# Kernel tuning notes

Hardware: AMD Instinct MI355X
Metric: run time of the kernel (lower is better)

The kernel has to match this reference:

```python
"""Hybrid decoder trunk: DEPTH layers, each with parallel head groups (S5 diagonal SSM + causal multi-scale pooling).

Per layer (pre-RMSNorm on every sub-layer, plain residual adds):
  h = x + 0.5 * SwiGLU_1(norm(x))                                  # macaron half-step FFN (before mixing)
  z = norm(h) @ W_in                                               # one combined input projection (D -> D)
  z_ssm = z[..., :512]  -> S5 (32 groups x 16 ch, 64-dim complex state each), Re(C s) + D u, GLU
  z_pool = z[..., 512:] -> 4 groups x 128 ch, trailing means over 2/4/8/16 positions minus token,
                           per-group linear map, per-channel scale
  h = h + concat(ssm_out, pool_out) @ W_out                        # one output projection
  h = h + 0.5 * SwiGLU_2(norm(h))                                  # macaron half-step FFN (after mixing)
  h = h + sigmoid(norm(h) @ W_gate) * (p[i] @ W_ple)               # gated per-layer input embedding
Output: final RMSNorm.

Inputs: x (BATCH, SEQ, D_MODEL) f32, p (DEPTH, BATCH, SEQ, 256) f32, per-layer weights stacked on a
leading DEPTH axis. Output: (BATCH, SEQ, D_MODEL).
"""
import math
import jax, jax.numpy as jnp
from jax import lax

D_MODEL = 1024
BATCH = 16
SEQ = 4096
DEPTH = 4

PLE_DIM = 256
D_FF = 2816
MIX_WIDTH = D_MODEL
SSM_WIDTH = MIX_WIDTH // 2
POOL_WIDTH = MIX_WIDTH - SSM_WIDTH
SSM_GROUP_CH = 16
SSM_GROUPS = SSM_WIDTH // SSM_GROUP_CH
SSM_STATE = 64
POOL_WINDOWS = (2, 4, 8, 16)
POOL_GROUP_CH = POOL_WIDTH // len(POOL_WINDOWS)
EPS = 1e-6
DT_MIN = 1e-3
DT_MAX = 1e-1


def rms_norm(x, g):
    x32 = x.astype(jnp.float32)
    y = x32 * lax.rsqrt(jnp.mean(x32 * x32, axis=-1, keepdims=True) + EPS)
    return (y * g.astype(jnp.float32)).astype(x.dtype)


def swiglu(x, wi, wo):
    gu = x @ wi
    g, u = jnp.split(gu, 2, axis=-1)
    return (jax.nn.silu(g) * u) @ wo


def _ssm_combine(e1, e2):
    a1, b1 = e1
    a2, b2 = e2
    return a1 * a2, a2 * b1 + b2


def s5_mixer(u, lam_re, lam_im, log_dt, b_re, b_im, c_re, c_im, d_skip, w_glu):
    """u: (B, L, SSM_WIDTH). Groups of 16 channels drive one 64-dim complex diagonal state (MIMO)."""
    bsz, seq, _ = u.shape
    f32 = jnp.float32
    u32 = u.astype(f32)
    ug = u32.reshape(bsz, seq, SSM_GROUPS, SSM_GROUP_CH)
    lam = lax.complex(lam_re.astype(f32), lam_im.astype(f32))
    dt = jnp.exp(log_dt.astype(f32))[:, None]
    lam_bar = jnp.exp(lam * dt)
    b = lax.complex(b_re.astype(f32), b_im.astype(f32))
    b_bar = ((lam_bar - 1.0) / lam)[..., None] * b
    bu = jnp.einsum('blgh,gph->blgp', ug.astype(jnp.complex64), b_bar)
    a = jnp.broadcast_to(lam_bar[None, None], (1, seq, SSM_GROUPS, SSM_STATE))
    _, states = lax.associative_scan(_ssm_combine, (a, bu), axis=1)
    c = lax.complex(c_re.astype(f32), c_im.astype(f32))
    y = jnp.real(jnp.einsum('blgp,ghp->blgh', states, c)).reshape(bsz, seq, SSM_WIDTH)
    y = y + d_skip.astype(f32) * u32
    y = jax.nn.gelu(y)
    y = y * jax.nn.sigmoid(y @ w_glu.astype(f32))
    return y.astype(u.dtype)


def pool_mixer(u, w_pool, scale):
    """u: (B, L, POOL_WIDTH). Causal trailing mean per group (window 2/4/8/16) minus token."""
    bsz, seq, _ = u.shape
    u32 = u.astype(jnp.float32)
    cs = lax.cumsum(u32, axis=1)
    count = jnp.arange(1, seq + 1, dtype=jnp.float32)[:, None]
    outs = []
    for gi, win in enumerate(POOL_WINDOWS):
        sl = slice(gi * POOL_GROUP_CH, (gi + 1) * POOL_GROUP_CH)
        cg = cs[..., sl]
        prev = jnp.pad(cg, ((0, 0), (win, 0), (0, 0)))[:, :seq]
        mean = (cg - prev) / jnp.minimum(count, float(win))
        outs.append((mean - u32[..., sl]) @ w_pool[gi].astype(jnp.float32))
    y = jnp.concatenate(outs, axis=-1) * scale.astype(jnp.float32)
    return y.astype(u.dtype)


def setup_inputs(seed: int = 0) -> dict:
    key = jax.random.key(seed)
    ks = jax.random.split(key, 32)
    f32 = jnp.float32
    nrm = lambda k, shape, s: jax.random.normal(k, shape, f32) * s
    n_idx = jnp.arange(SSM_STATE, dtype=f32)
    lam_re = -0.5 + nrm(ks[0], (DEPTH, SSM_GROUPS, SSM_STATE), 0.01)
    lam_im = math.pi * n_idx[None, None, :] + nrm(ks[1], (DEPTH, SSM_GROUPS, SSM_STATE), 0.01)
    log_dt = jax.random.uniform(ks[2], (DEPTH, SSM_GROUPS), f32, math.log(DT_MIN), math.log(DT_MAX))
    return {
        "x": nrm(ks[3], (BATCH, SEQ, D_MODEL), 1.0),
        "p": nrm(ks[4], (DEPTH, BATCH, SEQ, PLE_DIM), 1.0),
        "ffn1_norm": 1.0 + nrm(ks[5], (DEPTH, D_MODEL), 0.02),
        "ffn1_wi": nrm(ks[6], (DEPTH, D_MODEL, 2 * D_FF), D_MODEL ** -0.5),
        "ffn1_wo": nrm(ks[7], (DEPTH, D_FF, D_MODEL), D_FF ** -0.5),
        "mix_norm": 1.0 + nrm(ks[8], (DEPTH, D_MODEL), 0.02),
        "w_in": nrm(ks[9], (DEPTH, D_MODEL, MIX_WIDTH), D_MODEL ** -0.5),
        "ssm_lambda_re": lam_re,
        "ssm_lambda_im": lam_im,
        "ssm_log_dt": log_dt,
        "ssm_b_re": nrm(ks[10], (DEPTH, SSM_GROUPS, SSM_STATE, SSM_GROUP_CH), (2.0 * SSM_GROUP_CH) ** -0.5),
        "ssm_b_im": nrm(ks[11], (DEPTH, SSM_GROUPS, SSM_STATE, SSM_GROUP_CH), (2.0 * SSM_GROUP_CH) ** -0.5),
        "ssm_c_re": nrm(ks[12], (DEPTH, SSM_GROUPS, SSM_GROUP_CH, SSM_STATE), (2.0 * SSM_STATE) ** -0.5),
        "ssm_c_im": nrm(ks[13], (DEPTH, SSM_GROUPS, SSM_GROUP_CH, SSM_STATE), (2.0 * SSM_STATE) ** -0.5),
        "ssm_d": nrm(ks[14], (DEPTH, SSM_WIDTH), 1.0),
        "ssm_w_glu": nrm(ks[15], (DEPTH, SSM_WIDTH, SSM_WIDTH), SSM_WIDTH ** -0.5),
        "pool_w": nrm(ks[16], (DEPTH, len(POOL_WINDOWS), POOL_GROUP_CH, POOL_GROUP_CH), POOL_GROUP_CH ** -0.5),
        "pool_scale": 1.0 + nrm(ks[17], (DEPTH, POOL_WIDTH), 0.02),
        "w_out": nrm(ks[18], (DEPTH, MIX_WIDTH, D_MODEL), MIX_WIDTH ** -0.5),
        "ffn2_norm": 1.0 + nrm(ks[19], (DEPTH, D_MODEL), 0.02),
        "ffn2_wi": nrm(ks[20], (DEPTH, D_MODEL, 2 * D_FF), D_MODEL ** -0.5),
        "ffn2_wo": nrm(ks[21], (DEPTH, D_FF, D_MODEL), D_FF ** -0.5),
        "ple_norm": 1.0 + nrm(ks[22], (DEPTH, D_MODEL), 0.02),
        "ple_w_gate": nrm(ks[23], (DEPTH, D_MODEL, D_MODEL), D_MODEL ** -0.5),
        "ple_w_proj": nrm(ks[24], (DEPTH, PLE_DIM, D_MODEL), PLE_DIM ** -0.5),
        "final_norm": 1.0 + nrm(ks[25], (D_MODEL,), 0.02),
    }


def reference(x, p, ffn1_norm, ffn1_wi, ffn1_wo, mix_norm, w_in,
              ssm_lambda_re, ssm_lambda_im, ssm_log_dt, ssm_b_re, ssm_b_im, ssm_c_re, ssm_c_im,
              ssm_d, ssm_w_glu, pool_w, pool_scale, w_out,
              ffn2_norm, ffn2_wi, ffn2_wo, ple_norm, ple_w_gate, ple_w_proj, final_norm):
    h = x
    for i in range(DEPTH):
        h = h + 0.5 * swiglu(rms_norm(h, ffn1_norm[i]), ffn1_wi[i], ffn1_wo[i])
        z = rms_norm(h, mix_norm[i]) @ w_in[i]
        y_ssm = s5_mixer(z[..., :SSM_WIDTH], ssm_lambda_re[i], ssm_lambda_im[i], ssm_log_dt[i],
                         ssm_b_re[i], ssm_b_im[i], ssm_c_re[i], ssm_c_im[i], ssm_d[i], ssm_w_glu[i])
        y_pool = pool_mixer(z[..., SSM_WIDTH:], pool_w[i], pool_scale[i])
        h = h + jnp.concatenate([y_ssm, y_pool], axis=-1) @ w_out[i]
        h = h + 0.5 * swiglu(rms_norm(h, ffn2_norm[i]), ffn2_wi[i], ffn2_wo[i])
        gate = jax.nn.sigmoid((rms_norm(h, ple_norm[i]) @ ple_w_gate[i]).astype(jnp.float32))
        h = h + (gate * (p[i] @ ple_w_proj[i]).astype(jnp.float32)).astype(h.dtype)
    return rms_norm(h, final_norm)
```

## Files before the change

kernel.hip:

```cpp
#include <hip/hip_runtime.h>
#include <hip/hip_cooperative_groups.h>
#include <cstdio>
namespace cg = cooperative_groups;

#define LAS __attribute__((address_space(3)))
typedef unsigned short bf16_t;
typedef short bf16x8 __attribute__((ext_vector_type(8)));
typedef float f32x4 __attribute__((ext_vector_type(4)));
typedef float f32x2 __attribute__((ext_vector_type(2)));
typedef unsigned u32x4 __attribute__((ext_vector_type(4)));
typedef unsigned u32x2 __attribute__((ext_vector_type(2)));

constexpr int TT = 65536;
constexpr int SEQ = 4096;
constexpr int DM = 1024;
constexpr int FF = 2816;
constexpr int NLAYER = 4;
constexpr int NTHREADS = 512;
constexpr int STAGE_LDS = 131072;
constexpr int RS_LDS = 24576;
constexpr int LDS_BYTES = STAGE_LDS + RS_LDS;

constexpr size_t WS_HB0 = 0;
constexpr size_t WS_HB1 = 134217728ull;
// ... 126 lines not shown
        __builtin_amdgcn_global_load_lds((const GAS unsigned*)(_gb + _vo), (LAS unsigned*)(lds + (bufoff) + ldsw + _i * 8192), 16, 0, 0); } } while (0)
#define PG8_LDA(dst, b, h) do { _Pragma("unroll") for (int m = 0; m < 4; ++m) _Pragma("unroll") for (int k = 0; k < 2; ++k) dst[m][k] = *(const LAS bf16x8*)(lds + PG8_SA(b, h) + aoff + m * 2048 + k * 1024); } while (0)
#define PG8_LDB(dst, b, h) do { _Pragma("unroll") for (int n = 0; n < 2; ++n) _Pragma("unroll") for (int k = 0; k < 2; ++k) dst[n][k] = *(const LAS bf16x8*)(lds + PG8_SB(b, h) + boff + n * 2048 + k * 1024); } while (0)
#define PG8_MMA(ai, bj, At, Bt) do { __builtin_amdgcn_s_setprio(1); _Pragma("unroll") for (int m = 0; m < 4; ++m) _Pragma("unroll") for (int n = 0; n < 2; ++n) _Pragma("unroll") for (int k = 0; k < 2; ++k) \
        acc[ai][bj][m][n] = __builtin_amdgcn_mfma_f32_16x16x32_bf16(Bt[n][k], At[m][k], acc[ai][bj][m][n], 0, 0, 0); __builtin_amdgcn_s_setprio(0); } while (0)
#define PG8_WAIT_V(n) asm volatile("s_waitcnt vmcnt(" #n ")" ::: "memory")
#define PG8_WAIT_L(n) asm volatile("s_waitcnt lgkmcnt(" #n ")" ::: "memory")
#define PG8_BAR __builtin_amdgcn_s_barrier()
#define PG8_SCHED __builtin_amdgcn_sched_barrier(0)
    Unit cur, nxt; int ui = 0;
    if (!S.next(0, cur)) return;
    f32x4 acc[2][2][4][2];
#pragma unroll
    for (int a = 0; a < 2; ++a)
#pragma unroll
        for (int b = 0; b < 2; ++b)
#pragma unroll
            for (int m = 0; m < 4; ++m)
#pragma unroll
                for (int n = 0; n < 2; ++n) acc[a][b][m][n] = (f32x4){0.f, 0.f, 0.f, 0.f};
    bf16x8 At[4][2], B0[2][2], B1[2][2];
    const char* cA = (const char*)g.A + (size_t)cur.pm * tstep; const char* cB = (const char*)g.Bt + (size_t)cur.pn * tstep;
    PG8_STAGE(PG8_SB(0, 0), cB, voffB); PG8_STAGE(PG8_SA(0, 0), cA, voffA); PG8_STAGE(PG8_SB(0, 1), cB + hstep, voffB); PG8_STAGE(PG8_SA(0, 1), cA + hstep, voffA);
    if (wr == 1) PG8_BAR;
    PG8_WAIT_V(4); PG8_BAR;
    PG8_STAGE(PG8_SB(1, 0), cB + kstep, voffB); PG8_STAGE(PG8_SA(1, 0), cA + kstep, voffA); PG8_STAGE(PG8_SB(1, 1), cB + hstep + kstep, voffB);
    PG8_WAIT_V(6); PG8_BAR;
    for (;;) {
        const bool has_next = S.next(ui + 1, nxt);
        const char* nA = has_next ? (const char*)g.A + (size_t)nxt.pm * tstep : cA; const char* nB = has_next ? (const char*)g.Bt + (size_t)nxt.pn * tstep : cB;
#pragma nounroll
        for (int t = 0; t < nt; t += 2) {
            const bool last = (t == nt - 2);
            const char* a1 = cA + (size_t)(t + 1) * kstep;
            const char* a2 = last ? nA : cA + (size_t)(t + 2) * kstep; const char* b2 = last ? nB : cB + (size_t)(t + 2) * kstep;
            const char* a3 = a2 + kstep; const char* b3 = b2 + kstep;
            PG8_LDB(B0, 0, 0); PG8_SCHED; PG8_LDA(At, 0, 0); PG8_STAGE(PG8_SA(1, 1), a1 + hstep, voffA);
            PG8_WAIT_L(8); PG8_BAR; PG8_WAIT_L(0); PG8_MMA(0, 0, At, B0); PG8_BAR; PG8_SCHED;
            PG8_LDB(B1, 0, 1); PG8_STAGE(PG8_SB(0, 0), b2, voffB);
            PG8_BAR; PG8_WAIT_L(0); PG8_MMA(0, 1, At, B1); PG8_BAR;
            PG8_LDA(At, 0, 1); PG8_STAGE(PG8_SA(0, 0), a2, voffA);
            PG8_BAR; PG8_WAIT_L(0); PG8_MMA(1, 0, At, B0); PG8_BAR; PG8_SCHED;
            PG8_STAGE(PG8_SB(0, 1), b2 + hstep, voffB);
            PG8_WAIT_V(6); PG8_BAR; PG8_MMA(1, 1, At, B1); PG8_BAR;
            PG8_LDB(B0, 1, 0); PG8_SCHED; PG8_LDA(At, 1, 0); PG8_STAGE(PG8_SA(0, 1), a2 + hstep, voffA);
            PG8_WAIT_L(8); PG8_BAR; PG8_WAIT_L(0); PG8_MMA(0, 0, At, B0); PG8_BAR; PG8_SCHED;
            PG8_LDB(B1, 1, 1); PG8_STAGE(PG8_SB(1, 0), b3, voffB);
            PG8_BAR; PG8_WAIT_L(0); PG8_MMA(0, 1, At, B1); PG8_BAR;
            PG8_LDA(At, 1, 1); PG8_STAGE(PG8_SA(1, 0), a3, voffA);
            PG8_BAR; PG8_WAIT_L(0); PG8_MMA(1, 0, At, B0); PG8_BAR; PG8_SCHED;
            PG8_STAGE(PG8_SB(1, 1), b3 + hstep, voffB);
            PG8_WAIT_V(6); PG8_BAR; PG8_MMA(1, 1, At, B1); PG8_BAR;
        }
        E(acc, cur, ui, wr, wc, fr, fq);
        if (!has_next) break;
#pragma unroll
        for (int a = 0; a < 2; ++a)
#pragma unroll
            for (int b = 0; b < 2; ++b)
#pragma unroll
                for (int m = 0; m < 4; ++m)
#pragma unroll
                    for (int n = 0; n < 2; ++n) acc[a][b][m][n] = (f32x4){0.f, 0.f, 0.f, 0.f};
        cur = nxt; cA = nA; cB = nB; ++ui;
    }
    PG8_WAIT_V(0);
    if (wr == 0) PG8_BAR;
    PG8_BAR;
#undef PG8_SA
#undef PG8_SB
#undef PG8_STAGE
#undef PG8_LDA
#undef PG8_LDB
#undef PG8_MMA
#undef PG8_WAIT_V
#undef PG8_WAIT_L
#undef PG8_BAR
#undef PG8_SCHED
}
}
using pg8::Unit;
typedef f32x4 AccT[2][2][4][2];

struct EpiSwiGLU {
    bf16_t* O; const LAS float* rs;
    __device__ __forceinline__ void operator()(const AccT& acc, const Unit& u, int ui, int wr, int wc, int fr, int fq) const {
        const int col = u.pn * 128 + wc * 32 + 8 * fq;
#pragma unroll
        for (int ai = 0; ai < 2; ++ai)
#pragma unroll
            for (int m = 0; m < 4; ++m) {
                const int rl = ai * 128 + wr * 64 + m * 16 + fr; const float r = rs[((u.pm >> 3) & 3) * 256 + rl];
                const float nr = -1.4426950408889634f * r, r2 = r * r;
                unsigned w[4];
#pragma unroll
                for (int n = 0; n < 2; ++n)
#pragma unroll
                    for (int hlf = 0; hlf < 2; ++hlf) {
                        const f32x2 a = {acc[ai][0][m][n][2 * hlf], acc[ai][0][m][n][2 * hlf + 1]}, b = {acc[ai][1][m][n][2 * hlf], acc[ai][1][m][n][2 * hlf + 1]};
                        const f32x2 t = a * nr;
                        f32x2 d; d.x = __builtin_amdgcn_exp2f(t.x); d.y = __builtin_amdgcn_exp2f(t.y); d = d + 1.0f;
                        f32x2 q; q.x = __builtin_amdgcn_rcpf(d.x); q.y = __builtin_amdgcn_rcpf(d.y);
                        const f32x2 o = ((a * b) * r2) * q;
                        w[n * 2 + hlf] = cvt_pk_bf16(o.x, o.y);
                    }
                u32x4 wv; wv.x = w[0]; wv.y = w[1]; wv.z = w[2]; wv.w = w[3];
                *GP(u32x4, O + (size_t)(u.pm * 256 + rl) * FF + col) = wv;
            }
    }
};
template <int MODE> struct EpiH {
    const bf16_t* hin; bf16_t* hout; unsigned char* lo; float* ssp; float alpha; const bf16_t* proj; const LAS float* rs;
    template <int NM> __device__ __forceinline__ void round(const AccT& acc, const Unit& u, int ai, int m0, int wr, int wc, int fr, int fq) const {
        u32x4 hv[NM][2], pv[NM][2]; u32x2 lv[NM][2];
#pragma unroll
        for (int mm = 0; mm < NM; ++mm) {
            const int rl = ai * 128 + wr * 64 + (m0 + mm) * 16 + fr;
            const size_t off = (size_t)(u.pm * 256 + rl) * DM + u.pn * 256 + wc * 32 + 8 * fq;
#pragma unroll
            for (int bj = 0; bj < 2; ++bj) {
                hv[mm][bj] = *GP(const u32x4, hin + off + bj * 128); lv[mm][bj] = *GP(const u32x2, lo + off + bj * 128);
                if (MODE == 1) pv[mm][bj] = *GP(const u32x4, proj + off + bj * 128);
            }
        }
#pragma unroll
        for (int mm = 0; mm < NM; ++mm) {
            const int m = m0 + mm;
            const int rl = ai * 128 + wr * 64 + m * 16 + fr; const int row = u.pm * 256 + rl;
            const size_t off = (size_t)row * DM + u.pn * 256 + wc * 32 + 8 * fq;
            float r = 1.f; if (MODE == 1) r = rs[((u.pm >> 3) & 3) * 256 + rl];
            float ss = 0.f;
#pragma unroll
            for (int bj = 0; bj < 2; ++bj) {
                f32x4 d0, d1;
                if (MODE == 0) { d0 = acc[ai][bj][m][0] * alpha; d1 = acc[ai][bj][m][1] * alpha; }
                else {
                    const u32x4 p = pv[mm][bj];
                    const f32x4 a0 = acc[ai][bj][m][0] * r, a1 = acc[ai][bj][m][1] * r;
                    d0 = (f32x4){fsigmoid(a0[0]) * bflo(p.x), fsigmoid(a0[1]) * bfhi(p.x), fsigmoid(a0[2]) * bflo(p.y), fsigmoid(a0[3]) * bfhi(p.y)};
                    d1 = (f32x4){fsigmoid(a1[0]) * bflo(p.z), fsigmoid(a1[1]) * bfhi(p.z), fsigmoid(a1[2]) * bflo(p.w), fsigmoid(a1[3]) * bfhi(p.w)};
                }
                const u32x4 H = hv[mm][bj]; const u32x2 L = lv[mm][bj];
                const f32x4 o0 = ((f32x4){bflo(H.x), bfhi(H.x), bflo(H.y), bfhi(H.y)} + lo_unpack4(L.x)) + d0;
                const f32x4 o1 = ((f32x4){bflo(H.z), bfhi(H.z), bflo(H.w), bfhi(H.w)} + lo_unpack4(L.y)) + d1;
                u32x4 w; w.x = cvt_pk_bf16(o0[0], o0[1]); w.y = cvt_pk_bf16(o0[2], o0[3]); w.z = cvt_pk_bf16(o1[0], o1[1]); w.w = cvt_pk_bf16(o1[2], o1[3]);
                u32x2 wl; wl.x = lo_pack4(o0[0] - bflo(w.x), o0[1] - bfhi(w.x), o0[2] - bflo(w.y), o0[3] - bfhi(w.y));
                wl.y = lo_pack4(o1[0] - bflo(w.z), o1[1] - bfhi(w.z), o1[2] - bflo(w.w), o1[3] - bfhi(w.w));
                *GP(u32x4, hout + off + bj * 128) = w; *GP(u32x2, lo + off + bj * 128) = wl;
                ss += (o0[0] * o0[0] + o0[1] * o0[1]) + (o0[2] * o0[2] + o0[3] * o0[3]) + (o1[0] * o1[0] + o1[1] * o1[1]) + (o1[2] * o1[2] + o1[3] * o1[3]);
            }
            ss += __shfl_xor(ss, 16); ss += __shfl_xor(ss, 32);
            if (fq == 0) *GP(float, ssp + (size_t)(u.pn * 4 + wc) * TT + row) = ss;
        }
        asm volatile("" ::: "memory");
    }
    __device__ __forceinline__ void operator()(const AccT& acc, const Unit& u, int ui, int wr, int wc, int fr, int fq) const {
        if (MODE == 0) { round<4>(acc, u, 0, 0, wr, wc, fr, fq); round<4>(acc, u, 1, 0, wr, wc, fr, fq); }
        else { round<2>(acc, u, 0, 0, wr, wc, fr, fq); round<2>(acc, u, 0, 2, wr, wc, fr, fq); round<2>(acc, u, 1, 0, wr, wc, fr, fq); round<2>(acc, u, 1, 2, wr, wc, fr, fq); }
    }
};
struct EpiZ {
    bf16_t* Z; const LAS float* rs;
    __device__ __forceinline__ void operator()(const AccT& acc, const Unit& u, int ui, int wr, int wc, int fr, int fq) const {
#pragma unroll
        for (int ai = 0; ai < 2; ++ai)
#pragma unroll
            for (int m = 0; m < 4; ++m) {
                const int rl = ai * 128 + wr * 64 + m * 16 + fr; const float r = rs[((u.pm >> 3) & 3) * 256 + rl];
                bf16_t* p = Z + (size_t)(u.pm * 256 + rl) * DM + u.pn * 256 + wc * 32 + 8 * fq;
#pragma unroll
                for (int bj = 0; bj < 2; ++bj) { const f32x4 a0 = acc[ai][bj][m][0] * r, a1 = acc[ai][bj][m][1] * r;
                    u32x4 w; w.x = cvt_pk_bf16(a0[0], a0[1]); w.y = cvt_pk_bf16(a0[2], a0[3]); w.z = cvt_pk_bf16(a1[0], a1[1]); w.w = cvt_pk_bf16(a1[2], a1[3]);
                    *GP(u32x4, p + bj * 128) = w; }
            }
    }
};
struct EpiGLU {
    const bf16_t* Y; bf16_t* MIX;
    __device__ __forceinline__ void operator()(const AccT& acc, const Unit& u, int ui, int wr, int wc, int fr, int fq) const {
#pragma unroll
        for (int ai = 0; ai < 2; ++ai) {
            u32x4 yv[4][2];
#pragma unroll
            for (int m = 0; m < 4; ++m)
#pragma unroll
                for (int bj = 0; bj < 2; ++bj) yv[m][bj] = *GP(const u32x4, Y + (size_t)(u.pm * 256 + ai * 128 + wr * 64 + m * 16 + fr) * 512 + u.pn * 256 + bj * 128 + wc * 32 + 8 * fq);
#pragma unroll
            for (int m = 0; m < 4; ++m) {
                const int row = u.pm * 256 + ai * 128 + wr * 64 + m * 16 + fr;
#pragma unroll
                for (int bj = 0; bj < 2; ++bj) {
                    const int col = u.pn * 256 + bj * 128 + wc * 32 + 8 * fq;
                    const u32x4 y = yv[m][bj];
                    const f32x4 a0 = acc[ai][bj][m][0], a1 = acc[ai][bj][m][1];
                    u32x4 w;
                    w.x = cvt_pk_bf16(bflo(y.x) * fsigmoid(a0[0]), bfhi(y.x) * fsigmoid(a0[1]));
                    w.y = cvt_pk_bf16(bflo(y.y) * fsigmoid(a0[2]), bfhi(y.y) * fsigmoid(a0[3]));
                    w.z = cvt_pk_bf16(bflo(y.z) * fsigmoid(a1[0]), bfhi(y.z) * fsigmoid(a1[1]));
                    w.w = cvt_pk_bf16(bflo(y.w) * fsigmoid(a1[2]), bfhi(y.w) * fsigmoid(a1[3]));
                    *GP(u32x4, MIX + (size_t)row * DM + col) = w;
                }
            }
            asm volatile("" ::: "memory");
        }
    }
};
struct EpiProj {
    bf16_t* O;
    __device__ __forceinline__ void operator()(const AccT& acc, const Unit& u, int ui, int wr, int wc, int fr, int fq) const {
#pragma unroll
        for (int ai = 0; ai < 2; ++ai)
#pragma unroll
            for (int m = 0; m < 4; ++m) {
                const int row = u.pm * 256 + ai * 128 + wr * 64 + m * 16 + fr;
                bf16_t* p = O + (size_t)row * DM + u.pn * 256 + wc * 32 + 8 * fq;
#pragma unroll
                for (int bj = 0; bj < 2; ++bj) {
                    const f32x4 a0 = acc[ai][bj][m][0], a1 = acc[ai][bj][m][1];
                    u32x4 w; w.x = cvt_pk_bf16(a0[0], a0[1]); w.y = cvt_pk_bf16(a0[2], a0[3]); w.z = cvt_pk_bf16(a1[0], a1[1]); w.w = cvt_pk_bf16(a1[2], a1[3]);
                    *GP(u32x4, p + bj * 128) = w;
                }
            }
    }
};

__device__ __forceinline__ void build_rs(LAS float* rs, const float* ssp) {
    int tid = threadIdx.x, c = blockIdx.x; asm volatile("" : "+v"(tid), "+s"(c));
#pragma unroll
    for (int e2 = 0; e2 < 2; ++e2) {
        const int e = tid + e2 * NTHREADS, slot = e >> 8, t = e & 255;
        const int pm = 32 * (c & 7) + 8 * slot + ((c >> 3) & 7); const int row = pm * 256 + t; float sacc = 0.f;
#pragma unroll
        for (int q = 0; q < 16; ++q) sacc += *GP(const float, ssp + (size_t)q * TT + row);
        rs[slot * 256 + t] = 1.0f / sqrtf(sacc * (1.0f / 1024.0f) + 1e-6f);
    }
    __syncthreads();
}

__device__ __forceinline__ void convT_tile(const float* src, int ldsrc, const float* sc, bf16_t* dst, int dstld, int k0, int n0, int swiglu, LAS float* t) {
    const int tid = threadIdx.x;
    { const int r = tid >> 6, c4 = (tid & 63) * 4;
      int ncol = n0 + c4; if (swiglu) { const int blk = n0 >> 8; ncol = (c4 < 128) ? (128 * blk + c4) : (FF + 128 * blk + (c4 - 128)); }
      f32x4 v[8]; float sv[8];
#pragma unroll
      for (int i = 0; i < 8; ++i) { const int rr = r + 8 * i; v[i] = *(const f32x4*)(src + (size_t)(k0 + rr) * ldsrc + ncol); sv[i] = sc ? sc[k0 + rr] : 1.0f; }
#pragma unroll
      for (int i = 0; i < 8; ++i) { const int rr = r + 8 * i; t[rr * 257 + c4 + 0] = v[i][0] * sv[i]; t[rr * 257 + c4 + 1] = v[i][1] * sv[i]; t[rr * 257 + c4 + 2] = v[i][2] * sv[i]; t[rr * 257 + c4 + 3] = v[i][3] * sv[i]; } }
    __syncthreads();
    { const int nn = tid >> 1, kh = (tid & 1) * 32;
#pragma unroll
      for (int q = 0; q < 4; ++q) { float v[8];
#pragma unroll
          for (int j = 0; j < 8; ++j) v[j] = t[(kh + q * 8 + j) * 257 + nn];
          u32x4 w; w.x = cvt_pk_bf16(v[0], v[1]); w.y = cvt_pk_bf16(v[2], v[3]); w.z = cvt_pk_bf16(v[4], v[5]); w.w = cvt_pk_bf16(v[6], v[7]);
          *(u32x4*)(dst + (size_t)(n0 + nn) * dstld + k0 + kh + q * 8) = w; } }
    __syncthreads();
}
__device__ __forceinline__ void convT(const float* src, int ldsrc, const float* sc, bf16_t* dst, int dstld, int Krows, int Ncols, int swiglu, LAS float* t, int& base) {
    const int G = gridDim.x, nkt = Krows / 64, ntiles = nkt * (Ncols / 256);
    int first = ((int)blockIdx.x - (base % G) + G) % G;
    for (int idx = first; idx < ntiles; idx += G) {
        const int kt = idx % nkt, ntile = idx / nkt;
        convT_tile(src, ldsrc, sc, dst, dstld, kt * 64, ntile * 256, swiglu, t);
    }
    base += ntiles;
}
__device__ __forceinline__ void conv_poolout(const float* pw, const float* pscale, const float* wout, bf16_t* dst, LAS float* t, int& base) {
    const int G = gridDim.x, tid = threadIdx.x, ntiles = 8 * 16;
    int first = ((int)blockIdx.x - (base % G) + G) % G;
    for (int idx = first; idx < ntiles; idx += G) {
        const int k0 = (idx & 7) * 64, n0 = (idx >> 3) * 64;
        const int tn = tid & 63, tk = tid >> 6; const int kb = k0 + tk * 8; const int gi = kb >> 7, kk0 = kb & 127;
        float a[8];
#pragma unroll
        for (int i = 0; i < 8; ++i) a[i] = 0.f;
        const float* pwg = pw + (size_t)gi * 128 * 128 + (size_t)kk0 * 128;
        for (int m = 0; m < 128; ++m) {
            const float w = wout[(size_t)(512 + gi * 128 + m) * DM + n0 + tn] * pscale[gi * 128 + m];
#pragma unroll
            for (int i = 0; i < 8; ++i) a[i] += pwg[i * 128 + m] * w;
        }
#pragma unroll
        for (int i = 0; i < 8; ++i) t[(tk * 8 + i) * 65 + tn] = a[i];
        __syncthreads();
        { const int nn = tid >> 3, k8 = (tid & 7) * 8; float v[8];
#pragma unroll
          for (int j = 0; j < 8; ++j) v[j] = t[(k8 + j) * 65 + nn];
          u32x4 w; w.x = cvt_pk_bf16(v[0], v[1]); w.y = cvt_pk_bf16(v[2], v[3]); w.z = cvt_pk_bf16(v[4], v[5]); w.w = cvt_pk_bf16(v[6], v[7]);
          *(u32x4*)(dst + (size_t)(n0 + nn) * DM + 512 + k0 + k8) = w; }
        __syncthreads();
    }
    base += ntiles;
}

__device__ __forceinline__ void dsincos(double th, double& s, double& c) {
    const double k = rint(th * 0.63661977236758134308);
    const double r = (th - k * 1.57079632679489655800) - k * 6.123233995736766e-17;
    const double r2 = r * r;
    const double sp = r * (1.0 + r2 * (-1.0 / 6 + r2 * (1.0 / 120 + r2 * (-1.0 / 5040 + r2 * (1.0 / 362880 + r2 * (-1.0 / 39916800 + r2 * (1.0 / 6227020800.0)))))));
    const double cp = 1.0 + r2 * (-0.5 + r2 * (1.0 / 24 + r2 * (-1.0 / 720 + r2 * (1.0 / 40320 + r2 * (-1.0 / 3628800 + r2 * (1.0 / 479001600.0 + r2 * (-1.0 / 87178291200.0)))))));
    const int q = ((int)k) & 3;
    s = (q == 0) ? sp : (q == 1) ? cp : (q == 2) ? -sp : -cp;
    c = (q == 0) ? cp : (q == 1) ? -sp : (q == 2) ? -cp : sp;
}

__device__ void prologue(const Params& P, LAS unsigned char* lds) {
    const int tid = threadIdx.x, lane = tid & 63, wave = tid >> 6, G = gridDim.x;
    unsigned char* ws = P.ws;
    {
        const float* x = P.in[0]; bf16_t* hb = (bf16_t*)(ws + WS_HB0); unsigned char* lo = ws + WS_LO; float* ssp = (float*)(ws + WS_SSP0);
        for (int row = blockIdx.x * 8 + wave; row < TT; row += G * 8) {
            float ss = 0.f;
#pragma unroll
            for (int q = 0; q < 4; ++q) { const f32x4 v = *(const f32x4*)(x + (size_t)row * DM + q * 256 + lane * 4);
                ss += (v[0] * v[0] + v[1] * v[1]) + (v[2] * v[2] + v[3] * v[3]);
                u32x2 w; w.x = cvt_pk_bf16(v[0], v[1]); w.y = cvt_pk_bf16(v[2], v[3]); *(u32x2*)(hb + (size_t)row * DM + q * 256 + lane * 4) = w;
                *(unsigned*)(lo + (size_t)row * DM + q * 256 + lane * 4) = lo_pack4(v[0] - bflo(w.x), v[1] - bfhi(w.x), v[2] - bflo(w.y), v[3] - bfhi(w.y)); }
#pragma unroll
            for (int o = 32; o >= 1; o >>= 1) ss += __shfl_xor(ss, o);
            if (lane < 16) ssp[(size_t)lane * TT + row] = (lane == 0) ? ss : 0.f;
        }
    }
    {
        LAS float* t = (LAS float*)lds; int base = 0;
        for (int l = 0; l < NLAYER; ++l) {
            bf16_t* W = (bf16_t*)(ws + WS_W) + (size_t)l * LW;
            convT(P.in[3] + (size_t)l * DM * 2 * FF, 2 * FF, P.in[2] + l * DM, W + W_WI1, DM, DM, 2 * FF, 1, t, base);
            convT(P.in[4] + (size_t)l * FF * DM, DM, nullptr, W + W_WO1, FF, FF, DM, 0, t, base);
            convT(P.in[6] + (size_t)l * DM * DM, DM, P.in[5] + l * DM, W + W_WIN, DM, DM, DM, 0, t, base);
            convT(P.in[15] + (size_t)l * 512 * 512, 512, nullptr, W + W_GLU, 512, 512, 512, 0, t, base);
            convT(P.in[18] + (size_t)l * DM * DM, DM, nullptr, W + W_OUT, DM, 512, DM, 0, t, base);
            conv_poolout(P.in[16] + (size_t)l * 4 * 128 * 128, P.in[17] + l * 512, P.in[18] + (size_t)l * DM * DM, W + W_OUT, t, base);
            convT(P.in[20] + (size_t)l * DM * 2 * FF, 2 * FF, P.in[19] + l * DM, W + W_WI2, DM, DM, 2 * FF, 1, t, base);
            convT(P.in[21] + (size_t)l * FF * DM, DM, nullptr, W + W_WO2, FF, FF, DM, 0, t, base);
            convT(P.in[23] + (size_t)l * DM * DM, DM, P.in[22] + l * DM, W + W_GATE, DM, DM, DM, 0, t, base);
            convT(P.in[24] + (size_t)l * 256 * DM, DM, nullptr, W + W_PLE, 256, 256, DM, 0, t, base);
        }
    }
    {
        const int gt = blockIdx.x * NTHREADS + tid, nthr = G * NTHREADS;
        for (int it = gt; it < NLAYER * 2048; it += nthr) {
            const int l = it >> 11, gp = it & 2047, g = gp >> 6;
            const double lr = P.in[7][it], li = P.in[8][it]; const double dt = (double)expf(P.in[9][l * 32 + g]);
            double sn, cs; dsincos(li * dt, sn, cs); const double mag = (double)expf((float)(lr * dt));
            const float ar = (float)(mag * cs), ai = (float)(mag * sn);
            unsigned char* sb = ws + WS_SSM + (size_t)l * SSM_LBYTES;
            ((float*)(sb + SSM_LAMB))[gp * 2] = ar; ((float*)(sb + SSM_LAMB))[gp * 2 + 1] = ai;
            double pr = ar, pi = ai;
#pragma unroll
            for (int s = 0; s < 10; ++s) { const double nr = pr * pr - pi * pi, ni = 2.0 * pr * pi; pr = nr; pi = ni; }
            ((float*)(sb + SSM_LAMB1K))[gp * 2] = (float)pr; ((float*)(sb + SSM_LAMB1K))[gp * 2 + 1] = (float)pi;
            const double nr = mag * cs - 1.0, ni = mag * sn, den = lr * lr + li * li;
            const double qr = (nr * lr + ni * li) / den, qi = (ni * lr - nr * li) / den;
            bf16_t* Bf = (bf16_t*)(sb + SSM_BFRAG) + (size_t)g * 8 * 64 * 4;
            const float* bre = P.in[10] + (size_t)it * 16; const float* bim = P.in[11] + (size_t)it * 16;
            const int p = gp & 63, tq = p >> 4, frr = p & 15;
#pragma unroll
            for (int hh = 0; hh < 16; ++hh) { const double br = bre[hh], bi = bim[hh]; const int ln = (hh >> 2) * 16 + frr, i = hh & 3;
                Bf[((size_t)tq * 64 + ln) * 4 + i] = f2bf((float)(qr * br - qi * bi)); Bf[((size_t)(tq + 4) * 64 + ln) * 4 + i] = f2bf((float)(qr * bi + qi * br)); }
        }
        for (int it = gt; it < NLAYER * 32 * 4 * 64 * 8; it += nthr) {
            const int i = it & 7, ln = (it >> 3) & 63, kt = (it >> 9) & 3, g = (it >> 11) & 31, l = it >> 16;
            const int hh = ln & 15, k = 32 * kt + 8 * (ln >> 4) + i, p = k >> 1;
            const size_t ci = (((size_t)l * 32 + g) * 16 + hh) * 64 + p;
            const float v = (k & 1) ? -P.in[13][ci] : P.in[12][ci];
            ((bf16_t*)(ws + WS_SSM + (size_t)l * SSM_LBYTES + SSM_CFRAG))[it & 65535] = f2bf(v);
        }
    }
}

__device__ __forceinline__ void conv_p(const Params& P, int l) {
    const float* src = P.in[1] + (size_t)l * TT * 256; bf16_t* dst = (bf16_t*)(P.ws + WS_PB);
    const size_t n8 = (size_t)TT * 256 / 8, stride = (size_t)gridDim.x * NTHREADS;
    size_t i = (size_t)blockIdx.x * NTHREADS + threadIdx.x;
    for (; i + 3 * stride < n8; i += 4 * stride) {
        f32x4 a[4], b[4];
#pragma unroll
        for (int q = 0; q < 4; ++q) { a[q] = *(const f32x4*)(src + (i + q * stride) * 8); b[q] = *(const f32x4*)(src + (i + q * stride) * 8 + 4); }
#pragma unroll
        for (int q = 0; q < 4; ++q) { u32x4 w; w.x = cvt_pk_bf16(a[q][0], a[q][1]); w.y = cvt_pk_bf16(a[q][2], a[q][3]); w.z = cvt_pk_bf16(b[q][0], b[q][1]); w.w = cvt_pk_bf16(b[q][2], b[q][3]);
            *(u32x4*)(dst + (i + q * stride) * 8) = w; }
    }
    for (; i < n8; i += stride) {
        const f32x4 a = *(const f32x4*)(src + i * 8), b = *(const f32x4*)(src + i * 8 + 4);
        u32x4 w; w.x = cvt_pk_bf16(a[0], a[1]); w.y = cvt_pk_bf16(a[2], a[3]); w.z = cvt_pk_bf16(b[0], b[1]); w.w = cvt_pk_bf16(b[2], b[3]);
        *(u32x4*)(dst + i * 8) = w;
    }
}

typedef short bf16x4 __attribute__((ext_vector_type(4)));
template <int PASS> __device__ void ssm_pass(const Params& P, int l, LAS unsigned char* lds) {
    int tid = threadIdx.x; asm volatile("" : "+v"(tid));
    const int lane = tid & 63, wave = __builtin_amdgcn_readfirstlane(tid >> 6), G = gridDim.x, fr = lane & 15, fq = lane >> 4;
    unsigned char* ws = P.ws;
    const bf16_t* z = (const bf16_t*)(ws + WS_BIG + BIG_Z); float* E = (float*)(ws + WS_BIG + BIG_E); bf16_t* ypre = (bf16_t*)(ws + WS_BIG + BIG_YPRE);
    const unsigned char* sb = ws + WS_SSM + (size_t)l * SSM_LBYTES;
    const float* lamb = (const float*)(sb + SSM_LAMB); const float* lamb1k = (const float*)(sb + SSM_LAMB1K);
    const bf16_t* Bfrag = (const bf16_t*)(sb + SSM_BFRAG); const bf16_t* Cfrag = (const bf16_t*)(sb + SSM_CFRAG); const float* dskip = P.in[14] + l * 512;
    LAS unsigned char* BU = lds + wave * 12800;
    LAS unsigned char* SI = BU + 8448;
// ... 15 lines not shown
            dd = *(const f32x4*)(dskip + g * 16 + 4 * fq);
        }
        f32x2 sv = {sr, si}; const f32x2 axx = {a.x, a.x}, ayn = {-a.y, a.y};
        const bf16_t* zrow = z + (tok0 + fr) * DM + g * 16 + 4 * fq;
        u32x2 ucur = *(const u32x2*)zrow;
#pragma nounroll
        for (int mt = 0; mt < 64; ++mt) {
            u32x2 unext = ucur; if (mt < 63) unext = *(const u32x2*)(zrow + (size_t)(mt + 1) * 16 * DM);
            const bf16x4 af = __builtin_bit_cast(bf16x4, ucur);
            f32x4 d[8];
#pragma unroll
            for (int t = 0; t < 8; ++t) d[t] = __builtin_amdgcn_mfma_f32_16x16x16bf16_1k(af, bf[t], (f32x4){0.f, 0.f, 0.f, 0.f}, 0, 0, 0);
#pragma unroll
            for (int tq = 0; tq < 4; ++tq)
#pragma unroll
                for (int j = 0; j < 4; ++j) *(LAS f32x2*)(BU + (4 * fq + j) * 528 + (16 * tq + fr) * 8) = (f32x2){d[tq][j], d[tq + 4][j]};
            asm volatile("s_waitcnt lgkmcnt(0)" ::: "memory");
#pragma unroll
            for (int j = 0; j < 16; ++j) {
                const f32x2 bu = *(const LAS f32x2*)(BU + j * 528 + lane * 8);
                sv = __builtin_elementwise_fma(ayn, __builtin_shufflevector(sv, sv, 1, 0), __builtin_elementwise_fma(axx, sv, bu));
                if (PASS == 2) *(LAS unsigned*)(SI + j * 272 + lane * 4) = cvt_pk_bf16(sv.x, sv.y);
            }
            if (PASS == 2) {
                asm volatile("s_waitcnt lgkmcnt(0)" ::: "memory");
                f32x4 acc = (f32x4){0.f, 0.f, 0.f, 0.f};
#pragma unroll
                for (int kt = 0; kt < 4; ++kt) { const bf16x8 sv = *(const LAS bf16x8*)(SI + fr * 272 + (32 * kt + 8 * fq) * 2);
                    acc = __builtin_amdgcn_mfma_f32_16x16x32_bf16(cf[kt], sv, acc, 0, 0, 0); }
                const size_t tok = tok0 + 16 * mt + fr;
                float o[4];
                const float uf[4] = {bflo(ucur.x), bfhi(ucur.x), bflo(ucur.y), bfhi(ucur.y)};
#pragma unroll
                for (int j = 0; j < 4; ++j) { const float y = acc[j] + dd[j] * uf[j]; o[j] = y * fsigmoid(1.5957691216057308f * (y + 0.044715f * y * y * y)); }
                u32x2 w; w.x = cvt_pk_bf16(o[0], o[1]); w.y = cvt_pk_bf16(o[2], o[3]);
                *(u32x2*)(ypre + tok * 512 + g * 16 + 4 * fq) = w;
            }
            asm volatile("" ::: "memory");
            ucur = unext;
        }
        if (PASS == 1) *(f32x2*)(E + ((size_t)((b * 32 + g) * 4 + r) * 64 + lane) * 2) = sv;
    }
}

__device__ __forceinline__ float bf2f(bf16_t v) { return __uint_as_float(((unsigned)v) << 16); }
template <int W> __device__ __forceinline__ void pool_round2(const bf16_t* zpa, bf16_t* mpa, const bf16_t* zpb, bf16_t* mpb, int t0) {
    float a[W - 1 + 16], c[W - 1 + 16];
#pragma unroll
    for (int i = 0; i < W - 1 + 16; ++i) { const int t = t0 - (W - 1) + i; a[i] = (t >= 0) ? bf2f(zpa[(size_t)t * DM]) : 0.f; c[i] = (t >= 0) ? bf2f(zpb[(size_t)t * DM]) : 0.f; }
    float sa = 0.f, sc = 0.f;
#pragma unroll
    for (int i = 0; i < W - 1; ++i) { sa += a[i]; sc += c[i]; }
#pragma unroll
    for (int j = 0; j < 16; ++j) {
        const int t = t0 + j; const float va = a[W - 1 + j], vc = c[W - 1 + j]; sa += va; sc += vc;
        const float inv = 1.0f / (float)((t + 1 < W) ? t + 1 : W);
        mpa[(size_t)t * DM] = f2bf(sa * inv - va); mpb[(size_t)t * DM] = f2bf(sc * inv - vc);
        sa -= a[j]; sc -= c[j];
    }
}
__device__ void pool_phase(const Params& P) {
    int tid = threadIdx.x; asm volatile("" : "+v"(tid));
    const int G = gridDim.x; unsigned char* ws = P.ws;
    const bf16_t* z = (const bf16_t*)(ws + WS_BIG + BIG_Z); bf16_t* mix = (bf16_t*)(ws + WS_BIG + BIG_MIX);
    const int ch = tid, gi = __builtin_amdgcn_readfirstlane(ch >> 7);
    for (int q = blockIdx.x; q < 2048; q += G) {
        const int t0 = (q & 255) * 16, b0 = (q >> 8) * 2;
        const bf16_t* zpa = z + (size_t)b0 * SEQ * DM + 512 + ch; bf16_t* mpa = mix + (size_t)b0 * SEQ * DM + 512 + ch;
        const bf16_t* zpb = zpa + (size_t)SEQ * DM; bf16_t* mpb = mpa + (size_t)SEQ * DM;
        if (gi == 0) pool_round2<2>(zpa, mpa, zpb, mpb, t0); else if (gi == 1) pool_round2<4>(zpa, mpa, zpb, mpb, t0); else if (gi == 2) pool_round2<8>(zpa, mpa, zpb, mpb, t0); else pool_round2<16>(zpa, mpa, zpb, mpb, t0);
    }
}

__device__ void final_norm(const Params& P, const float* ssp, const bf16_t* hi, const unsigned char* lo) {
    const int tid = threadIdx.x, lane = tid & 63, wave = tid >> 6, G = gridDim.x;
    float* out = P.out; const float* fn = P.in[25];
    f32x4 w[4];
#pragma unroll
    for (int q = 0; q < 4; ++q) w[q] = *(const f32x4*)(fn + q * 256 + lane * 4);
    for (int row = blockIdx.x * 8 + wave; row < TT; row += G * 8) {
        float ss = (lane < 16) ? ssp[(size_t)lane * TT + row] : 0.f;
        u32x2 hv[4]; unsigned lv[4];
#pragma unroll
        for (int q = 0; q < 4; ++q) { hv[q] = *(const u32x2*)(hi + (size_t)row * DM + q * 256 + lane * 4); lv[q] = *(const unsigned*)(lo + (size_t)row * DM + q * 256 + lane * 4); }
#pragma unroll
        for (int o = 32; o >= 1; o >>= 1) ss += __shfl_xor(ss, o);
        const float r = 1.0f / sqrtf(ss * (1.0f / 1024.0f) + 1e-6f);
#pragma unroll
        for (int q = 0; q < 4; ++q) { const f32x4 v = (f32x4){bflo(hv[q].x), bfhi(hv[q].x), bflo(hv[q].y), bfhi(hv[q].y)} + lo_unpack4(lv[q]);
            *(f32x4*)(out + (size_t)row * DM + q * 256 + lane * 4) = v * r * w[q]; }
    }
}

__global__ void __launch_bounds__(NTHREADS, 2) mega_fwd(Params P) {
    extern __shared__ __attribute__((aligned(16))) unsigned char lds_raw[];
    LAS unsigned char* lds = (LAS unsigned char*)lds_raw;
    LAS float* rs = (LAS float*)(lds + STAGE_LDS);
    cg::grid_group grid = cg::this_grid();
#ifndef PHMASK
#define PHMASK 0xFFFF
#endif
#define HBC(l) ((bf16_t*)(wsb + (((l) & 1) ? WS_HB1 : WS_HB0)))
#define HBN(l) ((bf16_t*)(wsb + (((l) & 1) ? WS_HB0 : WS_HB1)))
#define SSPC(l) ((float*)(wsb + (((l) & 1) ? WS_SSP1 : WS_SSP0)))
#define SSPN(l) ((float*)(wsb + (((l) & 1) ? WS_SSP0 : WS_SSP1)))
#define WL(l) ((const bf16_t*)(wsb + WS_W) + (size_t)(l) * LW)
#define BIGP(T_, off) ((T_*)(wsb + WS_BIG + (off)))
#define LOP ((unsigned char*)(wsb + WS_LO))
    volatile LAS unsigned* xbst = (volatile LAS unsigned*)(lds + LDS_BYTES - 16);
    if (threadIdx.x < 4) xbst[threadIdx.x] = 0u;
    __syncthreads();
    const XcdBarrier xbar = xcd_barrier_post((unsigned*)(P.ws + WS_BAR), xbst);
    if (PHMASK & 1) prologue(P, lds);
    grid.sync();

    for (int ph = 0; ph < NLAYER * 11; ++ph) {
        const int l = ph / 11, k = ph - l * 11;
#ifndef REPK
#define REPK -1
#define REPN 1
#endif
        for (int rep = 0; rep < ((k == REPK) ? REPN : 1); ++rep) {
        int G = gridDim.x, cid = blockIdx.x; unsigned char* wsb = P.ws; asm volatile("" : "+s"(G), "+s"(cid), "+s"(wsb));
        switch (k) {
        case 0: if (PHMASK & 2) {
            pg8::RevOrder S; S.init(TT, 2 * FF, G, cid); build_rs(rs, SSPC(l));
            pg8::Gemm g{HBC(l), WL(l) + W_WI1, TT, 2 * FF, DM}; EpiSwiGLU E{BIGP(bf16_t, BIG_HID), rs}; pg8::gemm_phase(lds, g, S, E); } break;
        case 1: if (PHMASK & 4) {
            pg8::StaticOrder S; S.init(TT, DM, G, cid);
            pg8::Gemm g{BIGP(bf16_t, BIG_HID), WL(l) + W_WO1, TT, DM, FF}; EpiH<0> E{HBC(l), HBC(l), LOP, SSPC(l), 0.5f, nullptr, rs}; pg8::gemm_phase(lds, g, S, E); } break;
        case 2: if (PHMASK & 8) {
            pg8::RevOrder S; S.init(TT, DM, G, cid); build_rs(rs, SSPC(l));
            pg8::Gemm g{HBC(l), WL(l) + W_WIN, TT, DM, DM}; EpiZ E{BIGP(bf16_t, BIG_Z), rs}; pg8::gemm_phase(lds, g, S, E); } break;
        case 3: if (PHMASK & 16) {
            ssm_pass<1>(P, l, lds); pool_phase(P); conv_p(P, l); } break;
        case 4: if (PHMASK & 32) {
            ssm_pass<2>(P, l, lds); } break;
        case 5: if (PHMASK & 64) {
            pg8::StaticOrder S; S.init(TT, 512, G, cid);
            pg8::Gemm g{BIGP(bf16_t, BIG_YPRE), WL(l) + W_GLU, TT, 512, 512}; EpiGLU E{BIGP(bf16_t, BIG_YPRE), BIGP(bf16_t, BIG_MIX)}; pg8::gemm_phase(lds, g, S, E); } break;
        case 6: if (PHMASK & 128) {
            pg8::RevOrder S; S.init(TT, DM, G, cid);
            pg8::Gemm g{BIGP(bf16_t, BIG_MIX), WL(l) + W_OUT, TT, DM, DM}; EpiH<0> E{HBC(l), HBC(l), LOP, SSPC(l), 1.0f, nullptr, rs}; pg8::gemm_phase(lds, g, S, E); } break;
        case 7: if (PHMASK & 256) {
            pg8::StaticOrder S; S.init(TT, 2 * FF, G, cid); build_rs(rs, SSPC(l));
            pg8::Gemm g{HBC(l), WL(l) + W_WI2, TT, 2 * FF, DM}; EpiSwiGLU E{BIGP(bf16_t, BIG_HID), rs}; pg8::gemm_phase(lds, g, S, E); } break;
        case 8: if (PHMASK & 512) {
            pg8::RevOrder S; S.init(TT, DM, G, cid);
            pg8::Gemm g{BIGP(bf16_t, BIG_HID), WL(l) + W_WO2, TT, DM, FF}; EpiH<0> E{HBC(l), HBC(l), LOP, SSPC(l), 0.5f, nullptr, rs}; pg8::gemm_phase(lds, g, S, E); } break;
        case 9: if (PHMASK & 1024) {
            pg8::StaticOrder S; S.init(TT, DM, G, cid); build_rs(rs, SSPC(l));
            pg8::Gemm g{(const bf16_t*)(wsb + WS_PB), WL(l) + W_PLE, TT, DM, 256}; EpiProj E{BIGP(bf16_t, BIG_PROJ)}; pg8::gemm_phase(lds, g, S, E); } break;
        default: if (PHMASK & 1024) {
            pg8::StaticOrder S; S.init(TT, DM, G, cid);
            pg8::Gemm g{HBC(l), WL(l) + W_GATE, TT, DM, DM}; EpiH<1> E{HBC(l), HBN(l), LOP, SSPN(l), 1.0f, BIGP(bf16_t, BIG_PROJ), rs}; pg8::gemm_phase(lds, g, S, E); } break;
        }
        if (k != 9) xcd_barrier(xbar);
        }
    }
    if (PHMASK & 0x800) final_norm(P, (const float*)(P.ws + ((NLAYER & 1) ? WS_SSP1 : WS_SSP0)), (const bf16_t*)(P.ws + ((NLAYER & 1) ? WS_HB1 : WS_HB0)), (const unsigned char*)(P.ws + WS_LO));
}

extern "C" void kernel_launch(void* const* d_in, const int* in_sizes, int n_in, void* d_out, int out_size, void* d_ws, size_t ws_size, hipStream_t stream) {
    static int grid_blocks = 0;
    if (!grid_blocks) {
        int dev = 0, cus = 0, per_cu = 0;
        hipGetDevice(&dev);
// ... 15 lines not shown
```

Before: 12.63 ms.

## Store residual low bytes and PLE projection in MFMA-tile order, use fp8 intrinsics

The fp8 residual-remainder buffer and the PLE projection output now use a tile-native layout that matches the MFMA accumulator fragment order. Epilogue reads and writes become contiguous per wave instead of strided row-major accesses. The residual epilogue is also rewritten to use packed fp8 convert intrinsics, fma, and a rcp-based sigmoid, which trims VALU work. Every producer and consumer (init, EpiH, EpiProj, final norm) has to agree on the new indexing, which adds address arithmetic and risk of mismatch.

```diff
diff --git a/kernel.hip b/kernel.hip
--- a/kernel.hip
+++ b/kernel.hip
@@ -232,6 +232,12 @@
 using pg8::Unit;
 typedef f32x4 AccT[2][2][4][2];
 
+__device__ __forceinline__ size_t tn_slot(int pm, int pn, int wave, int ai, int m, int bj) { return ((size_t)((pm * 4 + pn) * 8 + wave) * 16 + (ai * 4 + m) * 2 + bj); }
+__device__ __forceinline__ size_t tn_index(int row, int col) {
+    const int pm = row >> 8, rl = row & 255, pn = col >> 8, cl = col & 255;
+    const int ai = rl >> 7, wr = (rl >> 6) & 1, m = (rl >> 4) & 3, fr = rl & 15, bj = cl >> 7, wc = (cl >> 5) & 3, fq = (cl >> 3) & 3, e = cl & 7;
+    return (tn_slot(pm, pn, wr * 4 + wc, ai, m, bj) * 64 + fq * 16 + fr) * 8 + e;
+}
 struct EpiSwiGLU {
     bf16_t* O; const LAS float* rs;
     __device__ __forceinline__ void operator()(const AccT& acc, const Unit& u, int ui, int wr, int wc, int fr, int fq) const {
@@ -269,8 +275,9 @@
             const size_t off = (size_t)(u.pm * 256 + rl) * DM + u.pn * 256 + wc * 32 + 8 * fq;
 #pragma unroll
             for (int bj = 0; bj < 2; ++bj) {
-                hv[mm][bj] = *GP(const u32x4, hin + off + bj * 128); lv[mm][bj] = *GP(const u32x2, lo + off + bj * 128);
-                if (MODE == 1) pv[mm][bj] = *GP(const u32x4, proj + off + bj * 128);
+                const size_t tn = (tn_slot(u.pm, u.pn, wr * 4 + wc, ai, m0 + mm, bj) * 64 + fq * 16 + fr) * 8;
+                hv[mm][bj] = *GP(const u32x4, hin + off + bj * 128); lv[mm][bj] = *GP(const u32x2, lo + tn);
+                if (MODE == 1) pv[mm][bj] = *GP(const u32x4, proj + tn);
             }
         }
 #pragma unroll
@@ -279,26 +286,34 @@
             const int rl = ai * 128 + wr * 64 + m * 16 + fr; const int row = u.pm * 256 + rl;
             const size_t off = (size_t)row * DM + u.pn * 256 + wc * 32 + 8 * fq;
             float r = 1.f; if (MODE == 1) r = rs[((u.pm >> 3) & 3) * 256 + rl];
-            float ss = 0.f;
+            f32x2 ss2 = {0.f, 0.f};
 #pragma unroll
             for (int bj = 0; bj < 2; ++bj) {
-                f32x4 d0, d1;
-                if (MODE == 0) { d0 = acc[ai][bj][m][0] * alpha; d1 = acc[ai][bj][m][1] * alpha; }
-                else {
-                    const u32x4 p = pv[mm][bj];
-                    const f32x4 a0 = acc[ai][bj][m][0] * r, a1 = acc[ai][bj][m][1] * r;
-                    d0 = (f32x4){fsigmoid(a0[0]) * bflo(p.x), fsigmoid(a0[1]) * bfhi(p.x), fsigmoid(a0[2]) * bflo(p.y), fsigmoid(a0[3]) * bfhi(p.y)};
-                    d1 = (f32x4){fsigmoid(a1[0]) * bflo(p.z), fsigmoid(a1[1]) * bfhi(p.z), fsigmoid(a1[2]) * bflo(p.w), fsigmoid(a1[3]) * bfhi(p.w)};
+                const u32x4 H = hv[mm][bj]; const u32x2 L = lv[mm][bj];
+                unsigned wh[4], wl[2] = {0u, 0u};
+#pragma unroll
+                for (int p = 0; p < 4; ++p) {
+                    const unsigned hw = (p == 0) ? H.x : (p == 1) ? H.y : (p == 2) ? H.z : H.w;
+                    const f32x2 a2 = {acc[ai][bj][m][p >> 1][2 * (p & 1)], acc[ai][bj][m][p >> 1][2 * (p & 1) + 1]};
+                    f32x2 d;
+                    if (MODE == 0) d = a2 * alpha;
+                    else { const unsigned pw = (p == 0) ? pv[mm][bj].x : (p == 1) ? pv[mm][bj].y : (p == 2) ? pv[mm][bj].z : pv[mm][bj].w;
+                        const f32x2 t = a2 * (-1.4426950408889634f * r);
+                        f32x2 e; e.x = __builtin_amdgcn_exp2f(t.x); e.y = __builtin_amdgcn_exp2f(t.y); e = e + 1.0f;
+                        f32x2 q; q.x = __builtin_amdgcn_rcpf(e.x); q.y = __builtin_amdgcn_rcpf(e.y);
+                        d = q * (f32x2){bflo(pw), bfhi(pw)}; }
+                    const f32x2 h2 = {bflo(hw), bfhi(hw)};
+                    const int lw = (int)((p < 2) ? L.x : L.y);
+                    const f32x2 l2 = (p & 1) ? __builtin_amdgcn_cvt_pk_f32_fp8(lw, true) : __builtin_amdgcn_cvt_pk_f32_fp8(lw, false);
+                    const f32x2 o = __builtin_elementwise_fma(l2, (f32x2){1.0f / 512.0f, 1.0f / 512.0f}, h2 + d);
+                    const unsigned w = cvt_pk_bf16(o.x, o.y); wh[p] = w;
+                    const f32x2 rem = (o - (f32x2){bflo(w), bfhi(w)}) * 512.0f;
+                    wl[p >> 1] = (p & 1) ? (unsigned)__builtin_amdgcn_cvt_pk_fp8_f32(rem.x, rem.y, (int)wl[p >> 1], true) : (unsigned)__builtin_amdgcn_cvt_pk_fp8_f32(rem.x, rem.y, (int)wl[p >> 1], false);
+                    ss2 = __builtin_elementwise_fma(o, o, ss2);
                 }
-                const u32x4 H = hv[mm][bj]; const u32x2 L = lv[mm][bj];
-                const f32x4 o0 = ((f32x4){bflo(H.x), bfhi(H.x), bflo(H.y), bfhi(H.y)} + lo_unpack4(L.x)) + d0;
-                const f32x4 o1 = ((f32x4){bflo(H.z), bfhi(H.z), bflo(H.w), bfhi(H.w)} + lo_unpack4(L.y)) + d1;
-                u32x4 w; w.x = cvt_pk_bf16(o0[0], o0[1]); w.y = cvt_pk_bf16(o0[2], o0[3]); w.z = cvt_pk_bf16(o1[0], o1[1]); w.w = cvt_pk_bf16(o1[2], o1[3]);
-                u32x2 wl; wl.x = lo_pack4(o0[0] - bflo(w.x), o0[1] - bfhi(w.x), o0[2] - bflo(w.y), o0[3] - bfhi(w.y));
-                wl.y = lo_pack4(o1[0] - bflo(w.z), o1[1] - bfhi(w.z), o1[2] - bflo(w.w), o1[3] - bfhi(w.w));
-                *GP(u32x4, hout + off + bj * 128) = w; *GP(u32x2, lo + off + bj * 128) = wl;
-                ss += (o0[0] * o0[0] + o0[1] * o0[1]) + (o0[2] * o0[2] + o0[3] * o0[3]) + (o1[0] * o1[0] + o1[1] * o1[1]) + (o1[2] * o1[2] + o1[3] * o1[3]);
+                *GP(u32x4, hout + off + bj * 128) = (u32x4){wh[0], wh[1], wh[2], wh[3]}; *GP(u32x2, lo + (tn_slot(u.pm, u.pn, wr * 4 + wc, ai, m, bj) * 64 + fq * 16 + fr) * 8) = (u32x2){wl[0], wl[1]};
             }
+            float ss = ss2.x + ss2.y;
             ss += __shfl_xor(ss, 16); ss += __shfl_xor(ss, 32);
             if (fq == 0) *GP(float, ssp + (size_t)(u.pn * 4 + wc) * TT + row) = ss;
         }
@@ -362,13 +377,11 @@
         for (int ai = 0; ai < 2; ++ai)
 #pragma unroll
             for (int m = 0; m < 4; ++m) {
-                const int row = u.pm * 256 + ai * 128 + wr * 64 + m * 16 + fr;
-                bf16_t* p = O + (size_t)row * DM + u.pn * 256 + wc * 32 + 8 * fq;
 #pragma unroll
                 for (int bj = 0; bj < 2; ++bj) {
                     const f32x4 a0 = acc[ai][bj][m][0], a1 = acc[ai][bj][m][1];
                     u32x4 w; w.x = cvt_pk_bf16(a0[0], a0[1]); w.y = cvt_pk_bf16(a0[2], a0[3]); w.z = cvt_pk_bf16(a1[0], a1[1]); w.w = cvt_pk_bf16(a1[2], a1[3]);
-                    *GP(u32x4, p + bj * 128) = w;
+                    *GP(u32x4, O + (tn_slot(u.pm, u.pn, wr * 4 + wc, ai, m, bj) * 64 + fq * 16 + fr) * 8) = w;
                 }
             }
     }
@@ -465,7 +478,7 @@
             for (int q = 0; q < 4; ++q) { const f32x4 v = *(const f32x4*)(x + (size_t)row * DM + q * 256 + lane * 4);
                 ss += (v[0] * v[0] + v[1] * v[1]) + (v[2] * v[2] + v[3] * v[3]);
                 u32x2 w; w.x = cvt_pk_bf16(v[0], v[1]); w.y = cvt_pk_bf16(v[2], v[3]); *(u32x2*)(hb + (size_t)row * DM + q * 256 + lane * 4) = w;
-                *(unsigned*)(lo + (size_t)row * DM + q * 256 + lane * 4) = lo_pack4(v[0] - bflo(w.x), v[1] - bfhi(w.x), v[2] - bflo(w.y), v[3] - bfhi(w.y)); }
+                *(unsigned*)(lo + tn_index(row, q * 256 + lane * 4)) = lo_pack4(v[0] - bflo(w.x), v[1] - bfhi(w.x), v[2] - bflo(w.y), v[3] - bfhi(w.y)); }
 #pragma unroll
             for (int o = 32; o >= 1; o >>= 1) ss += __shfl_xor(ss, o);
             if (lane < 16) ssp[(size_t)lane * TT + row] = (lane == 0) ? ss : 0.f;
@@ -647,7 +660,7 @@
         float ss = (lane < 16) ? ssp[(size_t)lane * TT + row] : 0.f;
         u32x2 hv[4]; unsigned lv[4];
 #pragma unroll
-        for (int q = 0; q < 4; ++q) { hv[q] = *(const u32x2*)(hi + (size_t)row * DM + q * 256 + lane * 4); lv[q] = *(const unsigned*)(lo + (size_t)row * DM + q * 256 + lane * 4); }
+        for (int q = 0; q < 4; ++q) { hv[q] = *(const u32x2*)(hi + (size_t)row * DM + q * 256 + lane * 4); lv[q] = *(const unsigned*)(lo + tn_index(row, q * 256 + lane * 4)); }
 #pragma unroll
         for (int o = 32; o >= 1; o >>= 1) ss += __shfl_xor(ss, o);
         const float r = 1.0f / sqrtf(ss * (1.0f / 1024.0f) + 1e-6f);
```

New measurement: 12.46 ms. About the same (-1.4%).
